# Kernel optimization log

Hardware: AMD Instinct MI355X
Metric: run time of the kernel (lower is better)

Reference implementation:

```python
import jax, jax.numpy as jnp
from jax import lax

D_MODEL = 1024
BATCH = 4
SEQ = 4096
DEPTH = 4

N_MEM = 256
MIX_HALF = D_MODEL // 2
A_HEADS = 4
A_HEAD_DIM = MIX_HALF // A_HEADS
DILATED_GROUPS = ((128, 1), (512, 4), (2048, 16))
PAD_MULTIPLE = 2048
RG_WIDTH = MIX_HALF
RG_BLOCKS = 4
RG_BLOCK_DIM = RG_WIDTH // RG_BLOCKS
RG_C = 8.0
CONV_WIDTH = 4
POOL_WINDOWS = (2, 4, 8, 16)
POOL_GROUP_DIM = D_MODEL // len(POOL_WINDOWS)
XA_HEADS = 4
XA_HEAD_DIM = D_MODEL // XA_HEADS
D_FF = 4 * D_MODEL
IN_COLS = 3 * MIX_HALF + 2 * RG_WIDTH
N_EVEN = (DEPTH + 1) // 2
N_ODD = DEPTH // 2
EPS = 1e-6


def rms_norm(x, g):
    xf = x.astype(jnp.float32)
    y = xf * lax.rsqrt(jnp.mean(xf * xf, axis=-1, keepdims=True) + EPS)
    return (y * g.astype(jnp.float32)).astype(x.dtype)


def dilated_window_attn(q, k, v, window, dilation):
    B, S, H, C = q.shape
    L = window // dilation
    nb = S // window

    def split(t):
        return t.reshape(B, nb, L, dilation, H, C)

    def with_prev(t):
        prev = jnp.pad(t, ((0, 0), (1, 0), (0, 0), (0, 0), (0, 0), (0, 0)))[:, :-1]
        return jnp.concatenate([prev, t], axis=2)

    qb = split(q)
    kc = with_prev(split(k))
    vc = with_prev(split(v))
    s = jnp.einsum('bnqrhc,bnkrhc->bnrhqk', qb, kc).astype(jnp.float32) * (C ** -0.5)
    qi = jnp.arange(L)[:, None]
    kj = jnp.arange(2 * L)[None, :]
    dist = qi + L - kj
    band = (dist >= 0) & (dist <= L)
    first = (jnp.arange(nb) == 0)[:, None, None]
    mask = band[None] & (jnp.logical_not(first) | (kj >= L)[None])
    s = jnp.where(mask[None, :, None, None], s, -jnp.inf)
    m = jnp.max(s, axis=-1, keepdims=True)
    p = jnp.exp(s - m)
    den = jnp.sum(p, axis=-1)
    o = jnp.einsum('bnrhqk,bnkrhc->bnqrhc', p, vc.astype(jnp.float32))
    den_t = den.transpose(0, 1, 4, 2, 3)
    o = o / den_t[..., None]
    lse = m[..., 0].transpose(0, 1, 4, 2, 3) + jnp.log(den_t)
    return o.reshape(B, S, H, C), lse.reshape(B, S, H)


def mixer_attn_rglru(h, w_in, q_g, k_g, conv_w, conv_b, ga_w, ga_b, gx_w, gx_b, lam, w_out):
    B, S, _ = h.shape
    proj = h @ w_in
    q, k, v, xr, gate = jnp.split(
        proj, [MIX_HALF, 2 * MIX_HALF, 3 * MIX_HALF, 3 * MIX_HALF + RG_WIDTH], axis=-1)

    q = rms_norm(q.reshape(B, S, A_HEADS, A_HEAD_DIM), q_g)
    k = rms_norm(k.reshape(B, S, A_HEADS, A_HEAD_DIM), k_g)
    v = v.reshape(B, S, A_HEADS, A_HEAD_DIM)
    Sp = -(-S // PAD_MULTIPLE) * PAD_MULTIPLE
    pad = ((0, 0), (0, Sp - S), (0, 0), (0, 0))
    qp, kp, vp = jnp.pad(q, pad), jnp.pad(k, pad), jnp.pad(v, pad)
    outs, lses = [], []
    for window, dilation in DILATED_GROUPS:
        o_g, lse_g = dilated_window_attn(qp, kp, vp, window, dilation)
        outs.append(o_g)
        lses.append(lse_g)
    wts = jax.nn.softmax(jnp.stack(lses), axis=0)
    o_a = jnp.sum(wts[..., None] * jnp.stack(outs), axis=0)[:, :S]
    o_a = o_a.reshape(B, S, MIX_HALF).astype(h.dtype)

    xpad = jnp.pad(xr, ((0, 0), (CONV_WIDTH - 1, 0), (0, 0)))
    xc = conv_b + sum(xpad[:, j:j + S] * conv_w[j] for j in range(CONV_WIDTH))
    xb = xc.reshape(B, S, RG_BLOCKS, RG_BLOCK_DIM)
    r = jax.nn.sigmoid(jnp.einsum('bsgc,gcd->bsgd', xb, ga_w).reshape(B, S, RG_WIDTH) + ga_b)
    i = jax.nn.sigmoid(jnp.einsum('bsgc,gcd->bsgd', xb, gx_w).reshape(B, S, RG_WIDTH) + gx_b)
    log_a = -RG_C * r.astype(jnp.float32) * jax.nn.softplus(-lam.astype(jnp.float32))
    a = jnp.exp(log_a)
    u = jnp.sqrt(-jnp.expm1(2.0 * log_a)) * (i * xc).astype(jnp.float32)

    def combine(e1, e2):
        a1, b1 = e1
        a2, b2 = e2
        return a1 * a2, a2 * b1 + b2

    _, hs = lax.associative_scan(combine, (a, u), axis=1)
    y_b = hs.astype(h.dtype) * jax.nn.gelu(gate)

    return jnp.concatenate([o_a, y_b], axis=-1) @ w_out


def pool_mixer(h, pool_w, scale):
    B, S, D = h.shape
    hf = h.astype(jnp.float32)
    cs = jnp.pad(jnp.cumsum(hf, axis=1), ((0, 0), (1, 0), (0, 0)))
    t = jnp.arange(S)
    diffs = []
    for g, w in enumerate(POOL_WINDOWS):
        sl = slice(g * POOL_GROUP_DIM, (g + 1) * POOL_GROUP_DIM)
        lo = jnp.maximum(t + 1 - w, 0)
        window_sum = cs[:, 1:, sl] - cs[:, lo, sl]
        count = jnp.minimum(t + 1, w).astype(jnp.float32)[None, :, None]
        diffs.append(window_sum / count - hf[..., sl])
    d = jnp.stack(diffs, axis=2)
    out = jnp.einsum('bsgc,gcd->bsgd', d, pool_w.astype(jnp.float32)).reshape(B, S, D)
    return (out * scale.astype(jnp.float32)).astype(h.dtype)


def memory_xattn(h, mem_n, w_q, w_kv, q_g, k_g, w_o):
    B, S, D = h.shape
    M = mem_n.shape[1]
    q = rms_norm((h @ w_q).reshape(B, S, XA_HEADS, XA_HEAD_DIM), q_g)
    k, v = jnp.split(mem_n @ w_kv, 2, axis=-1)
    k = rms_norm(k.reshape(B, M, XA_HEADS, XA_HEAD_DIM), k_g)
    v = v.reshape(B, M, XA_HEADS, XA_HEAD_DIM)
    s = jnp.einsum('bshc,bmhc->bhsm', q, k).astype(jnp.float32) * (XA_HEAD_DIM ** -0.5)
    p = jax.nn.softmax(s, axis=-1)
    o = jnp.einsum('bhsm,bmhc->bshc', p, v.astype(jnp.float32)).astype(h.dtype)
    return o.reshape(B, S, D) @ w_o


def sq_relu_mlp(h, w1, w2):
    return jnp.square(jax.nn.relu(h @ w1)) @ w2


def setup_inputs(seed: int = 0) -> dict:
    key = jax.random.key(seed)
    ks = jax.random.split(key, 26)
    f32 = jnp.float32

    def nrm(k, shape, fan_in):
        return jax.random.normal(k, shape, f32) * fan_in ** -0.5

    def gain(k, shape):
        return 1.0 + 0.02 * jax.random.normal(k, shape, f32)

    def bias(k, shape):
        return 0.02 * jax.random.normal(k, shape, f32)

    u = jax.random.uniform(ks[15], (N_EVEN, RG_WIDTH), f32, minval=0.9, maxval=0.999)
    s = u ** (1.0 / RG_C)
    lam = jnp.log(s) - jnp.log1p(-s)
    return {
        'x': jax.random.normal(ks[0], (BATCH, SEQ, D_MODEL), f32),
        'mem': jax.random.normal(ks[1], (BATCH, N_MEM, D_MODEL), f32),
        'mem_norm_g': gain(ks[2], (D_MODEL,)),
        'mix_norm_g': gain(ks[3], (DEPTH, D_MODEL)),
        'xattn_norm_g': gain(ks[4], (DEPTH, D_MODEL)),
        'mlp_norm_g': gain(ks[5], (DEPTH, D_MODEL)),
        'ev_w_in': nrm(ks[6], (N_EVEN, D_MODEL, IN_COLS), D_MODEL),
        'ev_q_norm_g': gain(ks[7], (N_EVEN, A_HEAD_DIM)),
        'ev_k_norm_g': gain(ks[8], (N_EVEN, A_HEAD_DIM)),
        'ev_conv_w': nrm(ks[9], (N_EVEN, CONV_WIDTH, RG_WIDTH), CONV_WIDTH),
        'ev_conv_b': bias(ks[10], (N_EVEN, RG_WIDTH)),
        'ev_gate_a_w': nrm(ks[11], (N_EVEN, RG_BLOCKS, RG_BLOCK_DIM, RG_BLOCK_DIM), RG_BLOCK_DIM),
        'ev_gate_a_b': bias(ks[12], (N_EVEN, RG_WIDTH)),
        'ev_gate_x_w': nrm(ks[13], (N_EVEN, RG_BLOCKS, RG_BLOCK_DIM, RG_BLOCK_DIM), RG_BLOCK_DIM),
        'ev_gate_x_b': bias(ks[14], (N_EVEN, RG_WIDTH)),
        'ev_lambda': lam,
        'ev_w_out': nrm(ks[16], (N_EVEN, 2 * MIX_HALF, D_MODEL), 2 * MIX_HALF),
        'od_pool_w': nrm(ks[17], (N_ODD, len(POOL_WINDOWS), POOL_GROUP_DIM, POOL_GROUP_DIM), POOL_GROUP_DIM),
        'od_scale': 0.5 + 0.05 * jax.random.normal(ks[18], (N_ODD, D_MODEL), f32),
        'xa_w_q': nrm(ks[19], (DEPTH, D_MODEL, D_MODEL), D_MODEL),
        'xa_w_kv': nrm(ks[20], (DEPTH, D_MODEL, 2 * D_MODEL), D_MODEL),
        'xa_q_norm_g': gain(ks[21], (DEPTH, XA_HEAD_DIM)),
        'xa_k_norm_g': gain(ks[22], (DEPTH, XA_HEAD_DIM)),
        'xa_w_o': nrm(ks[23], (DEPTH, D_MODEL, D_MODEL), D_MODEL),
        'mlp_w1': nrm(ks[24], (DEPTH, D_MODEL, D_FF), D_MODEL),
        'mlp_w2': nrm(ks[25], (DEPTH, D_FF, D_MODEL), D_FF),
    }


def reference(x, mem, mem_norm_g, mix_norm_g, xattn_norm_g, mlp_norm_g,
              ev_w_in, ev_q_norm_g, ev_k_norm_g, ev_conv_w, ev_conv_b,
              ev_gate_a_w, ev_gate_a_b, ev_gate_x_w, ev_gate_x_b, ev_lambda, ev_w_out,
              od_pool_w, od_scale,
              xa_w_q, xa_w_kv, xa_q_norm_g, xa_k_norm_g, xa_w_o,
              mlp_w1, mlp_w2):
    mem_n = rms_norm(mem, mem_norm_g)
    for l in range(DEPTH):
        h = rms_norm(x, mix_norm_g[l])
        if l % 2 == 0:
            e = l // 2
            x = x + mixer_attn_rglru(h, ev_w_in[e], ev_q_norm_g[e], ev_k_norm_g[e],
                                     ev_conv_w[e], ev_conv_b[e], ev_gate_a_w[e], ev_gate_a_b[e],
                                     ev_gate_x_w[e], ev_gate_x_b[e], ev_lambda[e], ev_w_out[e])
        else:
            o = l // 2
            x = x + pool_mixer(h, od_pool_w[o], od_scale[o])
        x = x + memory_xattn(rms_norm(x, xattn_norm_g[l]), mem_n, xa_w_q[l], xa_w_kv[l],
                             xa_q_norm_g[l], xa_k_norm_g[l], xa_w_o[l])
        x = x + sq_relu_mlp(rms_norm(x, mlp_norm_g[l]), mlp_w1[l], mlp_w2[l])
    return x
```

## Files before the change

### kernel.hip

```cpp
#include <hip/hip_runtime.h>
#include <cstdio>
#include <cstdint>

#ifndef MK_N_LAUNCHES
#define MK_N_LAUNCHES 1
#endif

#ifndef REP_P0
#define REP_P0 1
#endif
#ifndef REP_A1
#define REP_A1 1
#endif
#ifndef REP_A2
#define REP_A2 1
#endif
#ifndef REP_A3
#define REP_A3 1
#endif
#ifndef REP_A4
#define REP_A4 1
#endif
#ifndef REP_B1
#define REP_B1 1
#endif
#ifndef REP_B2
#define REP_B2 1
#endif
#ifndef REP_X1
#define REP_X1 1
#endif
#ifndef REP_X2
#define REP_X2 1
#endif
#ifndef REP_X3
#define REP_X3 1
#endif
#ifndef REP_X4
#define REP_X4 1
#endif
#ifndef REP_M1
#define REP_M1 1
#endif
#ifndef REP_M2
#define REP_M2 1
#endif
#ifndef REP_BAR
#define REP_BAR 1
#endif
#ifndef REP_ATTN
#define REP_ATTN 1
#endif
#ifndef REP_R1
#define REP_R1 1
#endif
#ifndef REP_KVF
// ... 322 lines not shown
        if (r < 4 * I_SQ) { const int l = r / I_SQ; p0_transpose_item(INP(19) + (size_t)l * D * D, D, D, (bf16*)(ws + WS_WQ) + (size_t)l * D * D, INP(4) + l * D, scr, r % I_SQ, lane); continue; } r -= 4 * I_SQ;
        if (r < 4 * I_SQ) { const int l = r / I_SQ; p0_transpose_item(INP(23) + (size_t)l * D * D, D, D, (bf16*)(ws + WS_WO) + (size_t)l * D * D, nullptr, scr, r % I_SQ, lane); continue; } r -= 4 * I_SQ;
        if (r < 8 * I_POOL) { const int mat = r / I_POOL, o = mat >> 2, g = mat & 3; p0_transpose_item(INP(17) + (size_t)mat * 65536, 256, 256, (bf16*)(ws + WS_POOLT) + (size_t)mat * 65536, INP(3) + (2 * o + 1) * D + g * 256, scr, r % I_POOL, lane); continue; } r -= 8 * I_POOL;
        { const int mat = r / I_G, kind = mat >> 3, eg = mat & 7, e = eg >> 2, g = eg & 3;
          p0_transpose_item((kind ? INP(13) : INP(11)) + (size_t)eg * 16384, 128, 128, (bf16*)(ws + WS_GT) + (size_t)((e * 2 + kind) * 4 + g) * 16384, nullptr, scr, r % I_G, lane); }
    }
    for (int m = gw; m < T; m += NGW) {
        const GAS f32x4* xr = (const GAS f32x4*)(INP(0) + (size_t)m * D) + lane; f32x4 v[4]; float s = 0.f;
#pragma unroll
        for (int j = 0; j < 4; ++j) { v[j] = xr[64 * j]; s += (v[j][0] * v[j][0] + v[j][1] * v[j][1]) + (v[j][2] * v[j][2] + v[j][3] * v[j][3]); }
        s = wave_sum(s);
        GAS v2u* o8 = (GAS v2u*)((bf16*)(ws + WS_XB) + (size_t)m * D) + lane;
#pragma unroll
        for (int j = 0; j < 4; ++j) { v2u w; w.x = pk2(v[j][0], v[j][1]); w.y = pk2(v[j][2], v[j][3]); o8[64 * j] = w; }
        if (lane < 16) ((float*)(ws + WS_SS))[(size_t)m * 16 + lane] = lane == 0 ? s : 0.f;
    }
    for (int m = gw; m < TM; m += NGW) {
        const GAS f32x4* xr = (const GAS f32x4*)(INP(1) + (size_t)m * D) + lane; const GAS f32x4* gr = (const GAS f32x4*)(INP(2)) + lane; f32x4 v[4]; float s = 0.f;
#pragma unroll
        for (int j = 0; j < 4; ++j) { v[j] = xr[64 * j]; s += (v[j][0] * v[j][0] + v[j][1] * v[j][1]) + (v[j][2] * v[j][2] + v[j][3] * v[j][3]); }
        const float rs = 1.0f / sqrtf(wave_sum(s) * (1.0f / D) + EPS);
        GAS v2u* o8 = (GAS v2u*)((bf16*)((unsigned char*)OUTP() + DO_MEMN) + (size_t)m * D) + lane;
#pragma unroll
        for (int j = 0; j < 4; ++j) { const f32x4 gg = gr[64 * j]; v2u w; w.x = pk2(v[j][0] * rs * gg[0], v[j][1] * rs * gg[1]); w.y = pk2(v[j][2] * rs * gg[2], v[j][3] * rs * gg[3]); o8[64 * j] = w; }
    }
}

__device__ __forceinline__ void kv_finalize(const Args& args, int gw, int NGW) {
    int tid_ = threadIdx.x; asm volatile("" : "+v"(tid_)); const int lane = tid_ & 63;
    const bf16* kvraw = (const bf16*)((unsigned char*)OUTP() + DO_KVRAW);
    bf16* Kn = (bf16*)(ld_ws(args) + WS_KN); bf16* Vt = (bf16*)(ld_ws(args) + WS_VT);
    for (int row = gw; row < 4 * TM * 4; row += NGW) {
        const int l = row >> 12, m = (row >> 2) & 1023, h = row & 3, b = m >> 8, key = m & 255;
        const v2u w = *(const GAS v2u*)(kvraw + ((size_t)(l * TM + m)) * 2048 + h * 256 + 4 * lane);
        const float k0 = bflo(w.x), k1 = bfhi(w.x), k2 = bflo(w.y), k3 = bfhi(w.y);
        const float ss = wave_sum((k0 * k0 + k1 * k1) + (k2 * k2 + k3 * k3));
        const float sc = (1.0f / sqrtf(ss * (1.0f / 256.0f) + EPS)) * (0.0625f * LOG2E);
        const f32x4 gk = *(const GAS f32x4*)(INP(22) + l * 256 + 4 * lane), gq = *(const GAS f32x4*)(INP(21) + l * 256 + 4 * lane);
        v2u o; o.x = pk2(k0 * sc * gk[0] * gq[0], k1 * sc * gk[1] * gq[1]); o.y = pk2(k2 * sc * gk[2] * gq[2], k3 * sc * gk[3] * gq[3]);
        *(GAS v2u*)(Kn + ((size_t)((l * 4 + b) * 4 + h) * 256 + key) * 256 + 4 * lane) = o;
    }
    for (int it = gw; it < 256; it += NGW) {
        const int l = it >> 6, b = (it >> 4) & 3, h = (it >> 2) & 3, kb = it & 3, key = 64 * kb + lane;
        const bf16* src = kvraw + ((size_t)(l * TM + b * 256 + key)) * 2048 + 1024 + h * 256;
        bf16* dst = Vt + ((size_t)((l * 4 + b) * 4 + h) * 256) * 256 + key;
        for (int dc = 0; dc < 32; ++dc) { const v4u w = *(const GAS v4u*)(src + 8 * dc);
            dst[(size_t)(8 * dc + 0) * 256] = (bf16)(w.x & 0xffffu); dst[(size_t)(8 * dc + 1) * 256] = (bf16)(w.x >> 16);
            dst[(size_t)(8 * dc + 2) * 256] = (bf16)(w.y & 0xffffu); dst[(size_t)(8 * dc + 3) * 256] = (bf16)(w.y >> 16);
            dst[(size_t)(8 * dc + 4) * 256] = (bf16)(w.z & 0xffffu); dst[(size_t)(8 * dc + 5) * 256] = (bf16)(w.z >> 16);
            dst[(size_t)(8 * dc + 6) * 256] = (bf16)(w.w & 0xffffu); dst[(size_t)(8 * dc + 7) * 256] = (bf16)(w.w >> 16); }
    }
}

__device__ __forceinline__ void attn_unit(LAS unsigned char* lds, const bf16* proj, const float* gq, const float* gk, bf16* num, float* den, int uid, int tid) {
    asm volatile("" : "+v"(tid));
    const int g = uid >> 9, rem = uid & 511, bh = rem >> 5, j = rem & 31;
    const int dsh = 2 * g, d = 1 << dsh, n = j >> dsh, r = j & (d - 1), b = bh >> 2, h = bh & 3;
    const int base = n * (128 << dsh) + r;
    const size_t rowb = (size_t)b * SEQ;
    {
        const int c = tid & 15;
        const f32x4 ga = *(const GAS f32x4*)(gk + 8 * c), gb = *(const GAS f32x4*)(gk + 8 * c + 4);
        v4u kk[8], vv[8];
#pragma unroll
        for (int i = 0; i < 8; ++i) { const int kj = (tid >> 4) + 32 * i, pos = base + (kj - 128) * d;
            if (pos >= 0) { const bf16* p = proj + (rowb + pos) * INC + 512 + h * 128 + 8 * c; kk[i] = *(const GAS v4u*)p; vv[i] = *(const GAS v4u*)(p + 512); }
            else { kk[i] = (v4u){0u, 0u, 0u, 0u}; vv[i] = (v4u){0u, 0u, 0u, 0u}; } }
#pragma unroll
        for (int i = 0; i < 8; ++i) { const int kj = (tid >> 4) + 32 * i;
            const float a0 = bflo(kk[i].x), a1 = bfhi(kk[i].x), a2 = bflo(kk[i].y), a3 = bfhi(kk[i].y), a4 = bflo(kk[i].z), a5 = bfhi(kk[i].z), a6 = bflo(kk[i].w), a7 = bfhi(kk[i].w);
            float ss = ((a0 * a0 + a1 * a1) + (a2 * a2 + a3 * a3)) + ((a4 * a4 + a5 * a5) + (a6 * a6 + a7 * a7));
            ss += __shfl_xor(ss, 1); ss += __shfl_xor(ss, 2); ss += __shfl_xor(ss, 4); ss += __shfl_xor(ss, 8);
            const float rk = __builtin_amdgcn_rsqf(ss * (1.0f / 128.0f) + EPS);
            v4u o; o.x = pk2(a0 * rk * ga[0], a1 * rk * ga[1]); o.y = pk2(a2 * rk * ga[2], a3 * rk * ga[3]); o.z = pk2(a4 * rk * gb[0], a5 * rk * gb[1]); o.w = pk2(a6 * rk * gb[2], a7 * rk * gb[3]);
            *(LAS v4u*)(lds + kj * 256 + ((c ^ (kj & 15)) << 4)) = o;
            *(LAS v4u*)(lds + 65536 + kj * 256 + ((c ^ ((kj & 7) << 1)) << 4)) = vv[i]; }
    }
    const int w = tid >> 6, lane = tid & 63, q = lane & 15, G = lane >> 4;
    const size_t qrow = rowb + base + (size_t)(16 * w + q) * d;
    bf16x8 Qf[4];
    {
        v4u qq[4]; float ss = 0.f;
#pragma unroll
        for (int ks = 0; ks < 4; ++ks) { qq[ks] = *(const GAS v4u*)(proj + qrow * INC + h * 128 + 32 * ks + 8 * G);
            const float a0 = bflo(qq[ks].x), a1 = bfhi(qq[ks].x), a2 = bflo(qq[ks].y), a3 = bfhi(qq[ks].y), a4 = bflo(qq[ks].z), a5 = bfhi(qq[ks].z), a6 = bflo(qq[ks].w), a7 = bfhi(qq[ks].w);
            ss += ((a0 * a0 + a1 * a1) + (a2 * a2 + a3 * a3)) + ((a4 * a4 + a5 * a5) + (a6 * a6 + a7 * a7)); }
        ss += __shfl_xor(ss, 16); ss += __shfl_xor(ss, 32);
        const float rq = __builtin_amdgcn_rsqf(ss * (1.0f / 128.0f) + EPS) * (0.08838834764831845f * LOG2E);
#pragma unroll
        for (int ks = 0; ks < 4; ++ks) { const f32x4 ga = *(const GAS f32x4*)(gq + 32 * ks + 8 * G), gb = *(const GAS f32x4*)(gq + 32 * ks + 8 * G + 4);
            v4u o; o.x = pk2(bflo(qq[ks].x) * rq * ga[0], bfhi(qq[ks].x) * rq * ga[1]); o.y = pk2(bflo(qq[ks].y) * rq * ga[2], bfhi(qq[ks].y) * rq * ga[3]);
            o.z = pk2(bflo(qq[ks].z) * rq * gb[0], bfhi(qq[ks].z) * rq * gb[1]); o.w = pk2(bflo(qq[ks].w) * rq * gb[2], bfhi(qq[ks].w) * rq * gb[3]);
            Qf[ks] = __builtin_bit_cast(bf16x8, o); }
    }
    __syncthreads();
    f32x4 s[9];
#pragma unroll
    for (int t = 0; t < 9; ++t) { s[t] = (f32x4){0.f, 0.f, 0.f, 0.f}; const int krow = 16 * (w + t) + q;
#pragma unroll
        for (int ks = 0; ks < 4; ++ks) { const bf16x8 Kf = *(const LAS bf16x8*)(lds + krow * 256 + (((4 * ks + G) ^ q) << 4));
            s[t] = __builtin_amdgcn_mfma_f32_16x16x32_bf16(Kf, Qf[ks], s[t], 0, 0, 0); } }
    float dsum = 0.f; const bool first = (n == 0);
#pragma unroll
    for (int t = 0; t < 9; ++t)
#pragma unroll
        for (int e = 0; e < 4; ++e) { const int kk = 4 * G + e; bool ok = true;
            if (t == 0) ok = kk >= q; if (t == 8) ok = kk <= q; if (first && (w + t) < 8) ok = false;
            const float p = ok ? __builtin_amdgcn_exp2f(s[t][e]) : 0.f; s[t][e] = p; dsum += p; }
    dsum += __shfl_xor(dsum, 16); dsum += __shfl_xor(dsum, 32);
    f32x4 o[8];
#pragma unroll
    for (int nt = 0; nt < 8; ++nt) o[nt] = (f32x4){0.f, 0.f, 0.f, 0.f};
    const int q4 = q >> 2, pp = q & 3;
#pragma unroll
    for (int si = 0; si < 5; ++si) {
        v4u pw; pw.x = pk2(s[2 * si][0], s[2 * si][1]); pw.y = pk2(s[2 * si][2], s[2 * si][3]);
        if (si < 4) { pw.z = pk2(s[2 * si + 1][0], s[2 * si + 1][1]); pw.w = pk2(s[2 * si + 1][2], s[2 * si + 1][3]); } else { pw.z = 0u; pw.w = 0u; }
        const bf16x8 Pf = __builtin_bit_cast(bf16x8, pw);
        const int key0 = 16 * (w + 2 * si) + 4 * G + q4, key1 = (si < 4) ? key0 + 16 : key0;
        const int sw0 = (key0 & 7) << 1, sw1 = (key1 & 7) << 1;
#pragma unroll
        for (int nt = 0; nt < 8; ++nt) { const int chunk = 2 * nt + (pp >> 1);
            const s16x4 v0 = __builtin_bit_cast(s16x4, __builtin_amdgcn_ds_read_tr16_b64_v4i16((LAS s16x4*)(lds + 65536 + key0 * 256 + ((chunk ^ sw0) << 4) + (pp & 1) * 8)));
            const s16x4 v1 = __builtin_bit_cast(s16x4, __builtin_amdgcn_ds_read_tr16_b64_v4i16((LAS s16x4*)(lds + 65536 + key1 * 256 + ((chunk ^ sw1) << 4) + (pp & 1) * 8)));
            const bf16x8 Vf = (bf16x8){v0[0], v0[1], v0[2], v0[3], v1[0], v1[1], v1[2], v1[3]};
            o[nt] = __builtin_amdgcn_mfma_f32_16x16x32_bf16(Vf, Pf, o[nt], 0, 0, 0); }
    }
    bf16* np = num + ((size_t)g * T + qrow) * 512 + h * 128 + 4 * G;
#pragma unroll
    for (int nt = 0; nt < 8; ++nt) { v2u wv; wv.x = pk2(o[nt][0], o[nt][1]); wv.y = pk2(o[nt][2], o[nt][3]); *(GAS v2u*)(np + 16 * nt) = wv; }
    if (G == 0) den[((size_t)g * T + qrow) * 4 + h] = dsum;
    __syncthreads();
}

__device__ __forceinline__ float rcp_(float x) { return __builtin_amdgcn_rcpf(x); }
__device__ __forceinline__ float sigmoid_fast(float x) { return rcp_(1.0f + __builtin_amdgcn_exp2f(-LOG2E * x)); }
__device__ __forceinline__ float gelu_tanh(float x) { const float u = 0.7978845608028654f * (x + 0.044715f * x * x * x); const float e = __builtin_amdgcn_exp2f((2.0f * LOG2E) * u); return x * (1.0f - rcp_(e + 1.0f)); }
__device__ __forceinline__ void r1_unit(LAS unsigned char* lds, const bf16* proj, const float* cw, const float* cb, const bf16* GaT, const bf16* GxT, const float* ba, const float* bx, const float* lam,
                                        bf16* Y0, bf16* Y1, float* Aend, float* Hend, int uid, int tid) {
    asm volatile("" : "+v"(tid));
    const int g = uid & 3, chunk = (uid >> 2) & 31, b = uid >> 7, t0 = chunk * 128;
    const size_t rowb = (size_t)b * SEQ;
    LAS unsigned char* lxc = lds; LAS unsigned char* lgt = lds + 32768; LAS unsigned char* ly0 = lds + 65536; LAS unsigned char* ly1 = lds + 98304;
    {
        const int c8 = tid & 15, ch0 = 128 * g + 8 * c8;
        float wj[4][8], bb[8];
#pragma unroll
        for (int jj = 0; jj < 4; ++jj) { const f32x4 a = *(const GAS f32x4*)(cw + jj * 512 + ch0), c = *(const GAS f32x4*)(cw + jj * 512 + ch0 + 4);
            wj[jj][0] = a[0]; wj[jj][1] = a[1]; wj[jj][2] = a[2]; wj[jj][3] = a[3]; wj[jj][4] = c[0]; wj[jj][5] = c[1]; wj[jj][6] = c[2]; wj[jj][7] = c[3]; }
        { const f32x4 a = *(const GAS f32x4*)(cb + ch0), c = *(const GAS f32x4*)(cb + ch0 + 4); bb[0] = a[0]; bb[1] = a[1]; bb[2] = a[2]; bb[3] = a[3]; bb[4] = c[0]; bb[5] = c[1]; bb[6] = c[2]; bb[7] = c[3]; }
#pragma unroll
        for (int i = 0; i < 4; ++i) { const int tt = (tid >> 4) + 32 * i, t = t0 + tt;
            float a[8];
#pragma unroll
            for (int e = 0; e < 8; ++e) a[e] = bb[e];
#pragma unroll
            for (int jj = 0; jj < 4; ++jj) { const int ts = t - 3 + jj;
                if (ts >= 0) { const v4u x = *(const GAS v4u*)(proj + (rowb + ts) * INC + 1536 + ch0);
                    a[0] += wj[jj][0] * bflo(x.x); a[1] += wj[jj][1] * bfhi(x.x); a[2] += wj[jj][2] * bflo(x.y); a[3] += wj[jj][3] * bfhi(x.y);
                    a[4] += wj[jj][4] * bflo(x.z); a[5] += wj[jj][5] * bfhi(x.z); a[6] += wj[jj][6] * bflo(x.w); a[7] += wj[jj][7] * bfhi(x.w); } }
            v4u o; o.x = pk2(a[0], a[1]); o.y = pk2(a[2], a[3]); o.z = pk2(a[4], a[5]); o.w = pk2(a[6], a[7]);
            *(LAS v4u*)(lxc + tt * 256 + ((c8 ^ (tt & 15)) << 4)) = o;
            *(LAS v4u*)(lgt + tt * 256 + ((c8 ^ (tt & 15)) << 4)) = *(const GAS v4u*)(proj + (rowb + t) * INC + 2048 + ch0); }
    }
    const int w = tid >> 6, lane = tid & 63, q = lane & 15, G = lane >> 4;
    const int dd = 16 * w + q, ch = 128 * g + dd;
    bf16x8 Wa[4], Wx[4];
#pragma unroll
    for (int ks = 0; ks < 4; ++ks) { Wa[ks] = __builtin_bit_cast(bf16x8, *(const GAS v4u*)(GaT + dd * 128 + 32 * ks + 8 * G)); Wx[ks] = __builtin_bit_cast(bf16x8, *(const GAS v4u*)(GxT + dd * 128 + 32 * ks + 8 * G)); }
    const float bav = ba[ch], bxv = bx[ch], lv = lam[ch]; const float sp8 = 8.0f * __logf(1.0f + __expf(-lv));
    __syncthreads();
    float Arun = 1.f, Hrun = 0.f;
    const int xoff = ((dd >> 3) << 4), xlo = (dd & 7) * 2;
#pragma unroll 2
    for (int tt8 = 0; tt8 < 8; ++tt8) {
        f32x4 aA = (f32x4){0.f, 0.f, 0.f, 0.f}, aX = (f32x4){0.f, 0.f, 0.f, 0.f};
#pragma unroll
        for (int ks = 0; ks < 4; ++ks) { const bf16x8 Xf = *(const LAS bf16x8*)(lxc + (16 * tt8 + q) * 256 + (((4 * ks + G) ^ q) << 4));
            aA = __builtin_amdgcn_mfma_f32_16x16x32_bf16(Xf, Wa[ks], aA, 0, 0, 0); aX = __builtin_amdgcn_mfma_f32_16x16x32_bf16(Xf, Wx[ks], aX, 0, 0, 0); }
        float Ac[4], Hc[4]; float Ar = 1.f, Hr = 0.f;
#pragma unroll
        for (int e = 0; e < 4; ++e) { const int tt = 16 * tt8 + 4 * G + e;
            const float xcv = bf1(*(const LAS bf16*)(lxc + tt * 256 + (xoff ^ ((tt & 15) << 4)) + xlo));
            const float rg = sigmoid_fast(aA[e] + bav), ig = sigmoid_fast(aX[e] + bxv), la = -sp8 * rg, a = __builtin_amdgcn_exp2f(LOG2E * la);
// ... 100 lines not shown
#if MK_N_LAUNCHES != 1
    const int lo = args.ph_lo, hi = args.ph_hi;
#endif
#if MK_N_LAUNCHES == 1
#define IN(k) true
#else
#define IN(k) (lo <= (k) && (k) < hi)
#endif
#define SEAM(k) do { if (MK_N_LAUNCHES == 1 && (k) + 1 < N_PHASES) { for (int b_ = 0; b_ < REP_BAR; ++b_) xcd_barrier(bar); } } while (0)
#define ZEROS ((const float*)(ws + WS_CTL + 32768))

#define SS ((float*)(ws + WS_SS))
#define QSS ((float*)(ws + WS_QSS))
#define LSUM ((float*)(ws + WS_LSUM))
#define DEN ((float*)(ws + WS_DEN))
#define AEND ((float*)(ws + WS_AEND))
#define HEND ((float*)(ws + WS_HEND))
#define XB ((bf16*)(ws + WS_XB))
#define PROJ ((bf16*)(ws + WS_PROJ))
#define NUM ((bf16*)(ws + WS_NUM))
#define AOUT ((bf16*)(ws + WS_AOUT))
#define QB ((bf16*)(ws + WS_Q))
#define PB ((bf16*)(ws + WS_P))
#define OB ((bf16*)(ws + WS_O))
#define HID ((bf16*)(ws + WS_HID))
#define Y0 ((bf16*)(ws + WS_Y0))
#define Y1 ((bf16*)(ws + WS_Y1))
#define KVRAW ((bf16*)((unsigned char*)OUTP() + DO_KVRAW))
#define MEMN ((bf16*)((unsigned char*)OUTP() + DO_MEMN))
#ifndef NO_PRO
    if (IN(0)) { REPEAT(REP_P0) { p0_prologue(args, lds, gw, NGW, wave); REP_SEAM(REP_P0); } SEAM(0); }
#endif

    for (int l = 0; l < 4; ++l) {
        const int pb = 1 + 10 * l;
        const float* xin = (l == 0) ? INP(0) : OUTP();
        if ((l & 1) == 0) {
            const int e = l >> 1;
            if (IN(pb + 0)) { REPEAT(REP_A1) {
                { pg8::Gemm g{XB, (const bf16*)(ws + WS_WIN) + (size_t)e * INC * D, D, D, D, ~0, 0, (long)256 * D, 30, 0};
                  pg8::StaticOrder S; S.init(T / 256, INC / 256, G, bid);
                  pg8::EpiBf16<1> E{PROJ, INC, SS, nullptr};
                  pg8::gemm_phase(lds, g, S, E); }
                if (l == 0) { pg8::Gemm g{MEMN, (const bf16*)(ws + WS_WKV), D, D, D, 3, 0, (long)256 * D, 2, (long)2048 * D};
                  pg8::StaticOrder S; S.init(16, 8, G - 128, bid >= 128 ? bid - 128 : (1 << 20));
                  pg8::EpiBf16<0> E{KVRAW, 2048, nullptr, nullptr};
                  pg8::gemm_phase(lds, g, S, E); }
                REP_SEAM(REP_A1); }
                SEAM(pb + 0); }
            if (IN(pb + 1)) { REPEAT(REP_A2) {
#ifndef NO_KVF
                if (l == 0) for (int r2_ = 0; r2_ < REP_KVF; ++r2_) kv_finalize(args, gw, NGW);
#endif
                for (int u = bid; u < 2048; u += G) {
#ifndef NO_ATTN
                    if (u < 1536) for (int r2_ = 0; r2_ < REP_ATTN; ++r2_) attn_unit(lds, PROJ, INP(7) + e * 128, INP(8) + e * 128, NUM, DEN, u, tid);
#endif
#ifndef NO_R1
                    if (u >= 1536) for (int r2_ = 0; r2_ < REP_R1; ++r2_) r1_unit(lds, PROJ, INP(9) + e * 2048, INP(10) + e * 512, (const bf16*)(ws + WS_GT) + (size_t)((e * 2 + 0) * 4 + ((u - 1536) & 3)) * 16384, (const bf16*)(ws + WS_GT) + (size_t)((e * 2 + 1) * 4 + ((u - 1536) & 3)) * 16384,
                                 INP(12) + e * 512, INP(14) + e * 512, INP(15) + e * 512, Y0, Y1, AEND, HEND, u - 1536, tid);
#endif
                }
                REP_SEAM(REP_A2); }
                SEAM(pb + 1); }
            if (IN(pb + 2)) { REPEAT(REP_A3) {
#ifndef NO_POST
                for (int u = bid; u < 256; u += G) post_unit(lds, NUM, DEN, Y0, Y1, AEND, HEND, AOUT, u, tid);
#endif
                REP_SEAM(REP_A3); }
                SEAM(pb + 2); }
            if (IN(pb + 3)) { REPEAT(REP_A4) {
                pg8::Gemm g{AOUT, (const bf16*)(ws + WS_WOUT) + (size_t)e * D * D, D, D, D, ~0, 0, (long)256 * D, 30, 0};
                pg8::StaticOrder S; S.init(T / 256, 4, G, bid);
                pg8::EpiRes E{rep_ ? OUTP() : xin, OUTP(), XB, SS, rep_ ? ZEROS : nullptr};
                pg8::gemm_phase(lds, g, S, E);
                REP_SEAM(REP_A4); }
                SEAM(pb + 3); }
        } else {
            const int o = l >> 1;
            if (IN(pb + 0)) { REPEAT(REP_B1) {
#ifndef NO_POOL
                for (int u = bid; u < 256; u += G) poolprep_unit(lds, OUTP(), SS, AOUT, u, tid);
#endif
                REP_SEAM(REP_B1); }
                SEAM(pb + 0); }
            if (IN(pb + 1)) { REPEAT(REP_B2) {
                pg8::Gemm g{AOUT, (const bf16*)(ws + WS_POOLT) + (size_t)o * 4 * 65536, D, 256, 256, ~0, 256, (long)65536, 30, 0};
                pg8::StaticOrder S; S.init(T / 256, 4, G, bid);
                pg8::EpiRes E{OUTP(), OUTP(), XB, SS, rep_ ? ZEROS : INP(18) + o * D};
                pg8::gemm_phase(lds, g, S, E);
                REP_SEAM(REP_B2); }
                SEAM(pb + 3); }
        }
        if (IN(pb + 4)) { REPEAT(REP_X1) {
            pg8::Gemm g{XB, (const bf16*)(ws + WS_WQ) + (size_t)l * D * D, D, D, D, ~0, 0, (long)256 * D, 30, 0};
            pg8::StaticOrder S; S.init(T / 256, 4, G, bid);
            pg8::EpiBf16<3> E{QB, D, SS, QSS};
            pg8::gemm_phase(lds, g, S, E);
            REP_SEAM(REP_X1); }
            SEAM(pb + 4); }
        if (IN(pb + 5)) { REPEAT(REP_X2) {
            pg8::Gemm g{QB, (const bf16*)(ws + WS_KN) + (size_t)l * 16 * 65536, D, 256, 256, ~0, 256, (long)65536, 4, (long)4 * 65536};
            pg8::StaticOrder S; S.init(T / 256, 4, G, bid);
            pg8::EpiBf16<4> E{PB, D, QSS, LSUM};
            pg8::gemm_phase(lds, g, S, E);
            REP_SEAM(REP_X2); }
            SEAM(pb + 5); }
        if (IN(pb + 6)) { REPEAT(REP_X3) {
            pg8::Gemm g{PB, (const bf16*)(ws + WS_VT) + (size_t)l * 16 * 65536, D, 256, 256, ~0, 256, (long)65536, 4, (long)4 * 65536};
            pg8::StaticOrder S; S.init(T / 256, 4, G, bid);
            pg8::EpiBf16<5> E{OB, D, LSUM, nullptr};
            pg8::gemm_phase(lds, g, S, E);
            REP_SEAM(REP_X3); }
            SEAM(pb + 6); }
        if (IN(pb + 7)) { REPEAT(REP_X4) {
// ... 54 lines not shown
```

Measured before the change: 2.679 ms.

## Reuse K/V tiles across consecutive attention windows via double-buffered LDS segments

Attention units are regrouped into per-block segments that walk several consecutive dilated windows. Each window's K/V tile is normalised and stored into one of two LDS slots and reused as the previous-window context for the next window, so every tile is loaded and normalised once instead of twice. Work assignment becomes static per block id with fixed segment lengths, and the RG-LRU units now run in a separate loop after attention. In exchange, parallelism within the phase drops and each block runs a serial chain of windows. An optional prefetch of the next window (off by default) could overlap global loads with compute.

```diff
diff --git a/kernel.hip b/kernel.hip
--- a/kernel.hip
+++ b/kernel.hip
@@ -2,6 +2,9 @@
 #include <cstdio>
 #include <cstdint>
 
+#ifndef ATT_PREFETCH
+#define ATT_NOPF 1
+#endif
 #ifndef MK_N_LAUNCHES
 #define MK_N_LAUNCHES 1
 #endif
@@ -430,84 +433,109 @@
     }
 }
 
-__device__ __forceinline__ void attn_unit(LAS unsigned char* lds, const bf16* proj, const float* gq, const float* gk, bf16* num, float* den, int uid, int tid) {
+struct AttnPre { v4u kk[4], vv[4], qq[4]; };
+__device__ __forceinline__ void attn_load(AttnPre& R, const bf16* proj, size_t rowb, int h, int base, int d, int tid, bool valid) {
+    const int c = tid & 15, w = tid >> 6, lane = tid & 63, q = lane & 15, G = lane >> 4;
+#pragma unroll
+    for (int i = 0; i < 4; ++i) { const int kr = (tid >> 4) + 32 * i;
+        if (valid) { const bf16* p = proj + (rowb + base + (size_t)kr * d) * INC + 512 + h * 128 + 8 * c; R.kk[i] = *(const GAS v4u*)p; R.vv[i] = *(const GAS v4u*)(p + 512); }
+        else { R.kk[i] = (v4u){0u, 0u, 0u, 0u}; R.vv[i] = (v4u){0u, 0u, 0u, 0u}; } }
+    if (valid) {
+        const size_t qrow = rowb + base + (size_t)(16 * w + q) * d;
+#pragma unroll
+        for (int ks = 0; ks < 4; ++ks) R.qq[ks] = *(const GAS v4u*)(proj + qrow * INC + h * 128 + 32 * ks + 8 * G); }
+}
+__device__ __forceinline__ void attn_store_kv(const AttnPre& R, LAS unsigned char* lds, int slot, const float* gk, int tid) {
+    const int c = tid & 15;
+    const f32x4 ga = *(const GAS f32x4*)(gk + 8 * c), gb = *(const GAS f32x4*)(gk + 8 * c + 4);
+#pragma unroll
+    for (int i = 0; i < 4; ++i) { const int kr = (tid >> 4) + 32 * i, lr = slot * 128 + kr;
+        const float a0 = bflo(R.kk[i].x), a1 = bfhi(R.kk[i].x), a2 = bflo(R.kk[i].y), a3 = bfhi(R.kk[i].y), a4 = bflo(R.kk[i].z), a5 = bfhi(R.kk[i].z), a6 = bflo(R.kk[i].w), a7 = bfhi(R.kk[i].w);
+        float ss = ((a0 * a0 + a1 * a1) + (a2 * a2 + a3 * a3)) + ((a4 * a4 + a5 * a5) + (a6 * a6 + a7 * a7));
+        ss += __shfl_xor(ss, 1); ss += __shfl_xor(ss, 2); ss += __shfl_xor(ss, 4); ss += __shfl_xor(ss, 8);
+        const float rk = __builtin_amdgcn_rsqf(ss * (1.0f / 128.0f) + EPS);
+        v4u o; o.x = pk2(a0 * rk * ga[0], a1 * rk * ga[1]); o.y = pk2(a2 * rk * ga[2], a3 * rk * ga[3]); o.z = pk2(a4 * rk * gb[0], a5 * rk * gb[1]); o.w = pk2(a6 * rk * gb[2], a7 * rk * gb[3]);
+        *(LAS v4u*)(lds + lr * 256 + ((c ^ (lr & 15)) << 4)) = o;
+        *(LAS v4u*)(lds + 65536 + lr * 256 + ((c ^ ((lr & 7) << 1)) << 4)) = R.vv[i]; }
+}
+__device__ __forceinline__ void attn_segment(LAS unsigned char* lds, const bf16* proj, const float* gq, const float* gk, bf16* num, float* den, int g, int bh, int r, int n0, int L, int tid) {
     asm volatile("" : "+v"(tid));
-    const int g = uid >> 9, rem = uid & 511, bh = rem >> 5, j = rem & 31;
-    const int dsh = 2 * g, d = 1 << dsh, n = j >> dsh, r = j & (d - 1), b = bh >> 2, h = bh & 3;
-    const int base = n * (128 << dsh) + r;
+    const int dsh = 2 * g, d = 1 << dsh, b = bh >> 2, h = bh & 3, wlen = 128 << dsh;
     const size_t rowb = (size_t)b * SEQ;
-    {
-        const int c = tid & 15;
-        const f32x4 ga = *(const GAS f32x4*)(gk + 8 * c), gb = *(const GAS f32x4*)(gk + 8 * c + 4);
-        v4u kk[8], vv[8];
-#pragma unroll
-        for (int i = 0; i < 8; ++i) { const int kj = (tid >> 4) + 32 * i, pos = base + (kj - 128) * d;
-            if (pos >= 0) { const bf16* p = proj + (rowb + pos) * INC + 512 + h * 128 + 8 * c; kk[i] = *(const GAS v4u*)p; vv[i] = *(const GAS v4u*)(p + 512); }
-            else { kk[i] = (v4u){0u, 0u, 0u, 0u}; vv[i] = (v4u){0u, 0u, 0u, 0u}; } }
-#pragma unroll
-        for (int i = 0; i < 8; ++i) { const int kj = (tid >> 4) + 32 * i;
-            const float a0 = bflo(kk[i].x), a1 = bfhi(kk[i].x), a2 = bflo(kk[i].y), a3 = bfhi(kk[i].y), a4 = bflo(kk[i].z), a5 = bfhi(kk[i].z), a6 = bflo(kk[i].w), a7 = bfhi(kk[i].w);
-            float ss = ((a0 * a0 + a1 * a1) + (a2 * a2 + a3 * a3)) + ((a4 * a4 + a5 * a5) + (a6 * a6 + a7 * a7));
-            ss += __shfl_xor(ss, 1); ss += __shfl_xor(ss, 2); ss += __shfl_xor(ss, 4); ss += __shfl_xor(ss, 8);
-            const float rk = __builtin_amdgcn_rsqf(ss * (1.0f / 128.0f) + EPS);
-            v4u o; o.x = pk2(a0 * rk * ga[0], a1 * rk * ga[1]); o.y = pk2(a2 * rk * ga[2], a3 * rk * ga[3]); o.z = pk2(a4 * rk * gb[0], a5 * rk * gb[1]); o.w = pk2(a6 * rk * gb[2], a7 * rk * gb[3]);
-            *(LAS v4u*)(lds + kj * 256 + ((c ^ (kj & 15)) << 4)) = o;
-            *(LAS v4u*)(lds + 65536 + kj * 256 + ((c ^ ((kj & 7) << 1)) << 4)) = vv[i]; }
-    }
     const int w = tid >> 6, lane = tid & 63, q = lane & 15, G = lane >> 4;
-    const size_t qrow = rowb + base + (size_t)(16 * w + q) * d;
-    bf16x8 Qf[4];
-    {
-        v4u qq[4]; float ss = 0.f;
-#pragma unroll
-        for (int ks = 0; ks < 4; ++ks) { qq[ks] = *(const GAS v4u*)(proj + qrow * INC + h * 128 + 32 * ks + 8 * G);
-            const float a0 = bflo(qq[ks].x), a1 = bfhi(qq[ks].x), a2 = bflo(qq[ks].y), a3 = bfhi(qq[ks].y), a4 = bflo(qq[ks].z), a5 = bfhi(qq[ks].z), a6 = bflo(qq[ks].w), a7 = bfhi(qq[ks].w);
-            ss += ((a0 * a0 + a1 * a1) + (a2 * a2 + a3 * a3)) + ((a4 * a4 + a5 * a5) + (a6 * a6 + a7 * a7)); }
-        ss += __shfl_xor(ss, 16); ss += __shfl_xor(ss, 32);
-        const float rq = __builtin_amdgcn_rsqf(ss * (1.0f / 128.0f) + EPS) * (0.08838834764831845f * LOG2E);
-#pragma unroll
-        for (int ks = 0; ks < 4; ++ks) { const f32x4 ga = *(const GAS f32x4*)(gq + 32 * ks + 8 * G), gb = *(const GAS f32x4*)(gq + 32 * ks + 8 * G + 4);
-            v4u o; o.x = pk2(bflo(qq[ks].x) * rq * ga[0], bfhi(qq[ks].x) * rq * ga[1]); o.y = pk2(bflo(qq[ks].y) * rq * ga[2], bfhi(qq[ks].y) * rq * ga[3]);
-            o.z = pk2(bflo(qq[ks].z) * rq * gb[0], bfhi(qq[ks].z) * rq * gb[1]); o.w = pk2(bflo(qq[ks].w) * rq * gb[2], bfhi(qq[ks].w) * rq * gb[3]);
-            Qf[ks] = __builtin_bit_cast(bf16x8, o); }
-    }
-    __syncthreads();
-    f32x4 s[9];
-#pragma unroll
-    for (int t = 0; t < 9; ++t) { s[t] = (f32x4){0.f, 0.f, 0.f, 0.f}; const int krow = 16 * (w + t) + q;
-#pragma unroll
-        for (int ks = 0; ks < 4; ++ks) { const bf16x8 Kf = *(const LAS bf16x8*)(lds + krow * 256 + (((4 * ks + G) ^ q) << 4));
-            s[t] = __builtin_amdgcn_mfma_f32_16x16x32_bf16(Kf, Qf[ks], s[t], 0, 0, 0); } }
-    float dsum = 0.f; const bool first = (n == 0);
-#pragma unroll
-    for (int t = 0; t < 9; ++t)
-#pragma unroll
-        for (int e = 0; e < 4; ++e) { const int kk = 4 * G + e; bool ok = true;
-            if (t == 0) ok = kk >= q; if (t == 8) ok = kk <= q; if (first && (w + t) < 8) ok = false;
-            const float p = ok ? __builtin_amdgcn_exp2f(s[t][e]) : 0.f; s[t][e] = p; dsum += p; }
-    dsum += __shfl_xor(dsum, 16); dsum += __shfl_xor(dsum, 32);
-    f32x4 o[8];
-#pragma unroll
-    for (int nt = 0; nt < 8; ++nt) o[nt] = (f32x4){0.f, 0.f, 0.f, 0.f};
-    const int q4 = q >> 2, pp = q & 3;
-#pragma unroll
-    for (int si = 0; si < 5; ++si) {
-        v4u pw; pw.x = pk2(s[2 * si][0], s[2 * si][1]); pw.y = pk2(s[2 * si][2], s[2 * si][3]);
-        if (si < 4) { pw.z = pk2(s[2 * si + 1][0], s[2 * si + 1][1]); pw.w = pk2(s[2 * si + 1][2], s[2 * si + 1][3]); } else { pw.z = 0u; pw.w = 0u; }
-        const bf16x8 Pf = __builtin_bit_cast(bf16x8, pw);
-        const int key0 = 16 * (w + 2 * si) + 4 * G + q4, key1 = (si < 4) ? key0 + 16 : key0;
-        const int sw0 = (key0 & 7) << 1, sw1 = (key1 & 7) << 1;
-#pragma unroll
-        for (int nt = 0; nt < 8; ++nt) { const int chunk = 2 * nt + (pp >> 1);
-            const s16x4 v0 = __builtin_bit_cast(s16x4, __builtin_amdgcn_ds_read_tr16_b64_v4i16((LAS s16x4*)(lds + 65536 + key0 * 256 + ((chunk ^ sw0) << 4) + (pp & 1) * 8)));
-            const s16x4 v1 = __builtin_bit_cast(s16x4, __builtin_amdgcn_ds_read_tr16_b64_v4i16((LAS s16x4*)(lds + 65536 + key1 * 256 + ((chunk ^ sw1) << 4) + (pp & 1) * 8)));
-            const bf16x8 Vf = (bf16x8){v0[0], v0[1], v0[2], v0[3], v1[0], v1[1], v1[2], v1[3]};
-            o[nt] = __builtin_amdgcn_mfma_f32_16x16x32_bf16(Vf, Pf, o[nt], 0, 0, 0); }
-    }
-    bf16* np = num + ((size_t)g * T + qrow) * 512 + h * 128 + 4 * G;
-#pragma unroll
-    for (int nt = 0; nt < 8; ++nt) { v2u wv; wv.x = pk2(o[nt][0], o[nt][1]); wv.y = pk2(o[nt][2], o[nt][3]); *(GAS v2u*)(np + 16 * nt) = wv; }
-    if (G == 0) den[((size_t)g * T + qrow) * 4 + h] = dsum;
+    AttnPre R;
+    attn_load(R, proj, rowb, h, (n0 - 1) * wlen + r, d, tid, n0 > 0);
+    attn_store_kv(R, lds, (n0 - 1) & 1, gk, tid);
+    attn_load(R, proj, rowb, h, n0 * wlen + r, d, tid, true);
+    attn_store_kv(R, lds, n0 & 1, gk, tid);
+    for (int n = n0; n < n0 + L; ++n) {
+        const int base = n * wlen + r;
+        const size_t qrow = rowb + base + (size_t)(16 * w + q) * d;
+        bf16x8 Qf[4];
+        {
+            float ss = 0.f;
+#pragma unroll
+            for (int ks = 0; ks < 4; ++ks) { const float a0 = bflo(R.qq[ks].x), a1 = bfhi(R.qq[ks].x), a2 = bflo(R.qq[ks].y), a3 = bfhi(R.qq[ks].y), a4 = bflo(R.qq[ks].z), a5 = bfhi(R.qq[ks].z), a6 = bflo(R.qq[ks].w), a7 = bfhi(R.qq[ks].w);
+                ss += ((a0 * a0 + a1 * a1) + (a2 * a2 + a3 * a3)) + ((a4 * a4 + a5 * a5) + (a6 * a6 + a7 * a7)); }
+            ss += __shfl_xor(ss, 16); ss += __shfl_xor(ss, 32);
+            const float rq = __builtin_amdgcn_rsqf(ss * (1.0f / 128.0f) + EPS) * (0.08838834764831845f * LOG2E);
+#pragma unroll
+            for (int ks = 0; ks < 4; ++ks) { const f32x4 ga = *(const GAS f32x4*)(gq + 32 * ks + 8 * G), gb = *(const GAS f32x4*)(gq + 32 * ks + 8 * G + 4);
+                v4u o; o.x = pk2(bflo(R.qq[ks].x) * rq * ga[0], bfhi(R.qq[ks].x) * rq * ga[1]); o.y = pk2(bflo(R.qq[ks].y) * rq * ga[2], bfhi(R.qq[ks].y) * rq * ga[3]);
+                o.z = pk2(bflo(R.qq[ks].z) * rq * gb[0], bfhi(R.qq[ks].z) * rq * gb[1]); o.w = pk2(bflo(R.qq[ks].w) * rq * gb[2], bfhi(R.qq[ks].w) * rq * gb[3]);
+                Qf[ks] = __builtin_bit_cast(bf16x8, o); }
+        }
+        __syncthreads();
+        const bool more = (n + 1 < n0 + L);
+#ifndef ATT_NOPF
+        if (more) attn_load(R, proj, rowb, h, base + wlen, d, tid, true);
+#endif
+        f32x4 s[9];
+#pragma unroll
+        for (int t = 0; t < 9; ++t) { s[t] = (f32x4){0.f, 0.f, 0.f, 0.f}; const int kt = w + t, lr = ((((n - 1) + (kt >> 3)) & 1) << 7) + ((kt & 7) << 4) + q;
+#pragma unroll
+            for (int ks = 0; ks < 4; ++ks) { const bf16x8 Kf = *(const LAS bf16x8*)(lds + lr * 256 + (((4 * ks + G) ^ q) << 4));
+                s[t] = __builtin_amdgcn_mfma_f32_16x16x32_bf16(Kf, Qf[ks], s[t], 0, 0, 0); } }
+        float dsum = 0.f; const bool first = (n == 0);
+#pragma unroll
+        for (int t = 0; t < 9; ++t)
+#pragma unroll
+            for (int e = 0; e < 4; ++e) { const int kk = 4 * G + e; bool ok = true;
+                if (t == 0) ok = kk >= q; if (t == 8) ok = kk <= q; if (first && (w + t) < 8) ok = false;
+                const float p = ok ? __builtin_amdgcn_exp2f(s[t][e]) : 0.f; s[t][e] = p; dsum += p; }
+        dsum += __shfl_xor(dsum, 16); dsum += __shfl_xor(dsum, 32);
+        f32x4 o[8];
+#pragma unroll
+        for (int nt = 0; nt < 8; ++nt) o[nt] = (f32x4){0.f, 0.f, 0.f, 0.f};
+        const int q4 = q >> 2, pp = q & 3;
+#pragma unroll
+        for (int si = 0; si < 5; ++si) {
+            v4u pw; pw.x = pk2(s[2 * si][0], s[2 * si][1]); pw.y = pk2(s[2 * si][2], s[2 * si][3]);
+            if (si < 4) { pw.z = pk2(s[2 * si + 1][0], s[2 * si + 1][1]); pw.w = pk2(s[2 * si + 1][2], s[2 * si + 1][3]); } else { pw.z = 0u; pw.w = 0u; }
+            const bf16x8 Pf = __builtin_bit_cast(bf16x8, pw);
+            const int kt0 = w + 2 * si, kt1 = (si < 4) ? kt0 + 1 : kt0;
+            const int key0 = ((((n - 1) + (kt0 >> 3)) & 1) << 7) + ((kt0 & 7) << 4) + 4 * G + q4, key1 = ((((n - 1) + (kt1 >> 3)) & 1) << 7) + ((kt1 & 7) << 4) + 4 * G + q4;
+            const int sw0 = (key0 & 7) << 1, sw1 = (key1 & 7) << 1;
+#pragma unroll
+            for (int nt = 0; nt < 8; ++nt) { const int chunk = 2 * nt + (pp >> 1);
+                const s16x4 v0 = __builtin_bit_cast(s16x4, __builtin_amdgcn_ds_read_tr16_b64_v4i16((LAS s16x4*)(lds + 65536 + key0 * 256 + ((chunk ^ sw0) << 4) + (pp & 1) * 8)));
+                const s16x4 v1 = __builtin_bit_cast(s16x4, __builtin_amdgcn_ds_read_tr16_b64_v4i16((LAS s16x4*)(lds + 65536 + key1 * 256 + ((chunk ^ sw1) << 4) + (pp & 1) * 8)));
+                const bf16x8 Vf = (bf16x8){v0[0], v0[1], v0[2], v0[3], v1[0], v1[1], v1[2], v1[3]};
+                o[nt] = __builtin_amdgcn_mfma_f32_16x16x32_bf16(Vf, Pf, o[nt], 0, 0, 0); }
+        }
+        bf16* np = num + ((size_t)g * T + qrow) * 512 + h * 128 + 4 * G;
+#pragma unroll
+        for (int nt = 0; nt < 8; ++nt) { v2u wv; wv.x = pk2(o[nt][0], o[nt][1]); wv.y = pk2(o[nt][2], o[nt][3]); *(GAS v2u*)(np + 16 * nt) = wv; }
+        if (G == 0) den[((size_t)g * T + qrow) * 4 + h] = dsum;
+        __syncthreads();
+#ifdef ATT_NOPF
+        if (more) attn_load(R, proj, rowb, h, base + wlen, d, tid, true);
+#endif
+#ifdef ATT_VMW
+        asm volatile("s_waitcnt vmcnt(0)" ::: "memory");
+#endif
+        if (more) attn_store_kv(R, lds, (n + 1) & 1, gk, tid);
+    }
     __syncthreads();
 }
 
@@ -714,15 +742,26 @@
 #ifndef NO_KVF
                 if (l == 0) for (int r2_ = 0; r2_ < REP_KVF; ++r2_) kv_finalize(args, gw, NGW);
 #endif
-                for (int u = bid; u < 2048; u += G) {
 #ifndef NO_ATTN
-                    if (u < 1536) for (int r2_ = 0; r2_ < REP_ATTN; ++r2_) attn_unit(lds, PROJ, INP(7) + e * 128, INP(8) + e * 128, NUM, DEN, u, tid);
+                for (int r2_ = 0; r2_ < REP_ATTN; ++r2_) {
+                    for (int sgi = 0; sgi < 2; ++sgi) {
+                        int g_, bh_, r_, n0_, L_;
+                        if (sgi == 1) { g_ = 2; bh_ = bid >> 4; r_ = bid & 15; n0_ = 0; L_ = 2; }
+                        else if (bid < 128) { g_ = 0; bh_ = bid >> 3; r_ = 0; n0_ = 4 * (bid & 7); L_ = 4; }
+                        else { const int id = bid - 128, chain = id >> 1; g_ = 1; bh_ = chain >> 2; r_ = chain & 3; n0_ = 4 * (id & 1); L_ = 4; }
+#ifdef ATT_L1
+                        for (int nn = n0_; nn < n0_ + L_; ++nn) attn_segment(lds, PROJ, INP(7) + e * 128, INP(8) + e * 128, NUM, DEN, g_, bh_, r_, nn, 1, tid);
+#else
+                        attn_segment(lds, PROJ, INP(7) + e * 128, INP(8) + e * 128, NUM, DEN, g_, bh_, r_, n0_, L_, tid);
+#endif
+                    }
+                }
 #endif
 #ifndef NO_R1
-                    if (u >= 1536) for (int r2_ = 0; r2_ < REP_R1; ++r2_) r1_unit(lds, PROJ, INP(9) + e * 2048, INP(10) + e * 512, (const bf16*)(ws + WS_GT) + (size_t)((e * 2 + 0) * 4 + ((u - 1536) & 3)) * 16384, (const bf16*)(ws + WS_GT) + (size_t)((e * 2 + 1) * 4 + ((u - 1536) & 3)) * 16384,
-                                 INP(12) + e * 512, INP(14) + e * 512, INP(15) + e * 512, Y0, Y1, AEND, HEND, u - 1536, tid);
-#endif
-                }
+                for (int u = bid; u < 512; u += G) for (int r2_ = 0; r2_ < REP_R1; ++r2_)
+                    r1_unit(lds, PROJ, INP(9) + e * 2048, INP(10) + e * 512, (const bf16*)(ws + WS_GT) + (size_t)((e * 2 + 0) * 4 + (u & 3)) * 16384, (const bf16*)(ws + WS_GT) + (size_t)((e * 2 + 1) * 4 + (u & 3)) * 16384,
+                            INP(12) + e * 512, INP(14) + e * 512, INP(15) + e * 512, Y0, Y1, AEND, HEND, u, tid);
+#endif
                 REP_SEAM(REP_A2); }
                 SEAM(pb + 1); }
             if (IN(pb + 2)) { REPEAT(REP_A3) {
```

Result: no change. 2.669 ms (-0.4%).
